# Performance work log

Measured on AMD Instinct MI355X. Metric: run time of the kernel, lower is better.

Reference implementation:

```python
import jax, jax.numpy as jnp
from jax import lax
import numpy as np

D_MODEL = 1024
BATCH = 8
SEQ = 4096
DEPTH = 1

MEM_LEN = 256
D_MIX = D_MODEL
DSA_HEADS = 8
DSA_HEAD_DIM = 64
IDX_HEADS = 8
IDX_DIM = 32
TOPK_MAX = 256
Q_BLOCK = 128
GLA_HEADS = 4
GLA_DK = 64
GLA_DV = 128
GLA_GATE_RANK = 16
GLA_GATE_TEMP = 16.0
GLA_CHUNK = 64
ROPE_THETA = 500000.0
ROPE_FRACTION = 4
XATTN_HEADS = 4
XATTN_HEAD_DIM = D_MODEL // XATTN_HEADS
PEER_N_KEYS = 128
PEER_N_EXPERTS = PEER_N_KEYS * PEER_N_KEYS
PEER_HEADS = 8
PEER_D_KEY = 256
PEER_TOPK = 16
PEER_BLOCK = 128
LN_EPS = 1e-5
RMS_EPS = 1e-6
DEEPNORM_ALPHA = (2.0 * DEPTH) ** 0.25
DEEPNORM_BETA = (8.0 * DEPTH) ** -0.25
IN_SPLITS = (
    DSA_HEADS * DSA_HEAD_DIM,
    DSA_HEADS * DSA_HEAD_DIM,
    DSA_HEADS * DSA_HEAD_DIM,
    IDX_HEADS * IDX_DIM,
    IDX_DIM,
    IDX_HEADS,
    GLA_HEADS * GLA_DK,
    GLA_HEADS * GLA_DK,
    GLA_HEADS * GLA_DV,
    GLA_GATE_RANK,
    GLA_HEADS * GLA_DV,
)
IN_IS_VALUE = (False, False, True, False, False, False, False, False, True, False, False)
IN_WIDTH = sum(IN_SPLITS)


def layer_norm(x, g, b):
    xf = x.astype(jnp.float32)
    mu = jnp.mean(xf, axis=-1, keepdims=True)
    var = jnp.mean(jnp.square(xf - mu), axis=-1, keepdims=True)
    return ((xf - mu) * lax.rsqrt(var + LN_EPS) * g.astype(jnp.float32) + b.astype(jnp.float32)).astype(x.dtype)


def rms_norm(x, g):
    xf = x.astype(jnp.float32)
    return xf * lax.rsqrt(jnp.mean(jnp.square(xf), axis=-1, keepdims=True) + RMS_EPS) * g.astype(jnp.float32)


def rotary_partial(x, positions):
    d = x.shape[-1]
    r = d // ROPE_FRACTION
    half = r // 2
    inv_freq = ROPE_THETA ** (-jnp.arange(half, dtype=jnp.float32) / half)
    ang = positions.astype(jnp.float32)[..., None] * inv_freq
    cos = jnp.cos(ang)[:, :, None, :]
    sin = jnp.sin(ang)[:, :, None, :]
    xf = x.astype(jnp.float32)
    x1, x2, x_pass = xf[..., :half], xf[..., half:r], xf[..., r:]
    out = jnp.concatenate([x1 * cos - x2 * sin, x2 * cos + x1 * sin, x_pass], axis=-1)
    return out.astype(x.dtype)


def dsa_attention(q, k, v, q_idx, k_idx, w_idx):
    B, S = q.shape[0], q.shape[1]
    n_sel = min(TOPK_MAX, S // 4)
    nb = S // Q_BLOCK

    def to_blocks(a):
        return jnp.moveaxis(a.reshape((B, nb, Q_BLOCK) + a.shape[2:]), 1, 0)

    k_idx_f = k_idx.astype(jnp.float32)
    key_pos = jnp.arange(S)
    b_ix = jnp.arange(B)[:, None, None]
    idx_scale = IDX_DIM ** -0.5
    w_scale = IDX_HEADS ** -0.5
    attn_scale = DSA_HEAD_DIM ** -0.5

    def block(args):
        blk, qb, qib, wb = args
        q_pos = blk * Q_BLOCK + jnp.arange(Q_BLOCK)
        causal = key_pos[None, :] <= q_pos[:, None]
        dots = jnp.einsum('bqhd,bsd->bqhs', qib.astype(jnp.float32), k_idx_f) * idx_scale
        score = jnp.einsum('bqh,bqhs->bqs', wb.astype(jnp.float32) * w_scale, jax.nn.relu(dots))
        score = jnp.where(causal[None], score, -jnp.inf)
        _, sel = lax.top_k(score, n_sel)
        valid = sel <= q_pos[None, :, None]
        k_sel = k[b_ix, sel]
        v_sel = v[b_ix, sel]
        logits = jnp.einsum('bqhd,bqkhd->bqhk', qb.astype(jnp.float32), k_sel.astype(jnp.float32)) * attn_scale
        logits = jnp.where(valid[:, :, None, :], logits, -jnp.inf)
        p = jax.nn.softmax(logits, axis=-1)
        return jnp.einsum('bqhk,bqkhd->bqhd', p.astype(v.dtype), v_sel)

    outs = lax.map(block, (jnp.arange(nb), to_blocks(q), to_blocks(q_idx), to_blocks(w_idx)))
    return jnp.moveaxis(outs, 0, 1).reshape(B, S, DSA_HEADS * DSA_HEAD_DIM)


def gla_chunked(q, k, v, log_a):
    B, S, H, dk = q.shape
    dv = v.shape[-1]
    C = GLA_CHUNK
    N = S // C

    def chunks(a):
        return a.astype(jnp.float32).reshape(B, N, C, H, a.shape[-1]).transpose(0, 3, 1, 2, 4)

    qc = chunks(q) * dk ** -0.5
    kc, vc, ac = chunks(k), chunks(v), chunks(log_a)
    bcum = jnp.cumsum(ac, axis=3)
    b_last = bcum[:, :, :, -1:, :]
    q_dec = qc * jnp.exp(bcum)
    k_inv = kc * jnp.exp(-bcum)
    k_to_end = kc * jnp.exp(b_last - bcum)
    causal = jnp.tril(jnp.ones((C, C), dtype=bool))
    attn = jnp.where(causal, jnp.einsum('bhncd,bhnsd->bhncs', q_dec, k_inv), 0.0)
    o_intra = jnp.einsum('bhncs,bhnse->bhnce', attn, vc)
    chunk_kv = jnp.einsum('bhnsd,bhnse->bhnde', k_to_end, vc)
    chunk_decay = jnp.exp(b_last[:, :, :, 0, :])

    def step(state, inp):
        decay, kv = inp
        return decay[..., None] * state + kv, state

    init = jnp.zeros((B, H, dk, dv), jnp.float32)
    _, prev = lax.scan(step, init, (jnp.moveaxis(chunk_decay, 2, 0), jnp.moveaxis(chunk_kv, 2, 0)))
    prev = jnp.moveaxis(prev, 0, 2)
    o_inter = jnp.einsum('bhncd,bhnde->bhnce', q_dec, prev)
    return (o_intra + o_inter).transpose(0, 2, 3, 1, 4).reshape(B, S, H, dv)


def hybrid_mixer(x, positions, w_in, gate_up, gate_bias, norm_g, w_out):
    B, S, _ = x.shape
    proj = jnp.einsum('bsd,de->bse', x, w_in)
    splits = np.cumsum(IN_SPLITS)[:-1].tolist()
    (q, k, v, q_idx, k_idx, w_idx, g_q, g_k, g_v, g_lr, g_r) = jnp.split(proj, splits, axis=-1)

    def heads(a, n):
        return a.reshape(B, S, n, a.shape[-1] // n)

    q = rotary_partial(heads(q, DSA_HEADS), positions)
    k = rotary_partial(heads(k, DSA_HEADS), positions)
    q_idx = rotary_partial(heads(q_idx, IDX_HEADS), positions)
    k_idx = rotary_partial(k_idx[:, :, None, :], positions)[:, :, 0, :]
    y_dsa = dsa_attention(q, k, heads(v, DSA_HEADS), q_idx, k_idx, w_idx)

    log_a = jax.nn.log_sigmoid((g_lr @ gate_up + gate_bias).astype(jnp.float32)) / GLA_GATE_TEMP
    o = gla_chunked(heads(g_q, GLA_HEADS), heads(g_k, GLA_HEADS), heads(g_v, GLA_HEADS),
                    log_a.reshape(B, S, GLA_HEADS, GLA_DK))
    o = rms_norm(o, norm_g).reshape(B, S, GLA_HEADS * GLA_DV).astype(x.dtype)
    y_gla = o * jax.nn.silu(g_r)

    y = jnp.concatenate([y_dsa, y_gla], axis=-1)
    return y @ w_out


def memory_cross_attention(x, mem, w_q, w_k, w_v, w_o):
    B, S, _ = x.shape
    M = mem.shape[1]
    q = (x @ w_q).reshape(B, S, XATTN_HEADS, XATTN_HEAD_DIM)
    k = (mem @ w_k).reshape(B, M, XATTN_HEADS, XATTN_HEAD_DIM)
    v = (mem @ w_v).reshape(B, M, XATTN_HEADS, XATTN_HEAD_DIM)
    logits = jnp.einsum('bshd,bmhd->bhsm', q.astype(jnp.float32), k.astype(jnp.float32)) * XATTN_HEAD_DIM ** -0.5
    p = jax.nn.softmax(logits, axis=-1).astype(v.dtype)
    o = jnp.einsum('bhsm,bmhd->bshd', p, v).reshape(B, S, D_MODEL)
    return o @ w_o


def peer(x, w_query, sub_keys_1, sub_keys_2, expert_down, expert_up):
    B, S, D = x.shape
    half = PEER_D_KEY // 2
    q = (x @ w_query).reshape(B, S, PEER_HEADS, PEER_D_KEY).astype(jnp.float32)
    s1 = jnp.einsum('bshd,nd->bshn', q[..., :half], sub_keys_1.astype(jnp.float32))
    s2 = jnp.einsum('bshd,nd->bshn', q[..., half:], sub_keys_2.astype(jnp.float32))
    v1, i1 = lax.top_k(s1, PEER_TOPK)
    v2, i2 = lax.top_k(s2, PEER_TOPK)
    n_cand = PEER_TOPK * PEER_TOPK
    cand = (v1[..., :, None] + v2[..., None, :]).reshape(B, S, PEER_HEADS, n_cand)
    cand_idx = (i1[..., :, None] * PEER_N_KEYS + i2[..., None, :]).reshape(B, S, PEER_HEADS, n_cand)
    top_s, pos = lax.top_k(cand, PEER_TOPK)
    experts = jnp.take_along_axis(cand_idx, pos, axis=-1)
    gates = jax.nn.softmax(top_s, axis=-1)

    T = B * S
    nb = T // PEER_BLOCK
    hk = PEER_HEADS * PEER_TOPK
    xb = x.reshape(nb, PEER_BLOCK, D)
    eb = experts.reshape(nb, PEER_BLOCK, hk)
    gb = gates.reshape(nb, PEER_BLOCK, hk)

    def block(args):
        xt, et, gt = args
        u = expert_down[et]
        act = jax.nn.gelu(jnp.einsum('td,tkd->tk', xt, u).astype(jnp.float32), approximate=False)
        vv = expert_up[et]
        return jnp.einsum('tk,tkd->td', (gt * act).astype(xt.dtype), vv)

    y = lax.map(block, (xb, eb, gb))
    return y.reshape(B, S, D)


def setup_inputs(seed: int = 0) -> dict:
    key = jax.random.key(seed)
    ks = jax.random.split(key, 24)
    f32 = jnp.float32
    nrm = lambda k, shape, scale: jax.random.normal(k, shape, f32) * scale
    col_scale = jnp.concatenate([jnp.full((n,), DEEPNORM_BETA if is_v else 1.0, f32)
                                 for n, is_v in zip(IN_SPLITS, IN_IS_VALUE)])
    return {
        "x": nrm(ks[0], (BATCH, SEQ, D_MODEL), 1.0),
        "positions": jnp.broadcast_to(jnp.arange(SEQ, dtype=jnp.int32)[None, :], (BATCH, SEQ)),
        "mem": nrm(ks[1], (BATCH, MEM_LEN, D_MODEL), 1.0),
        "w_in": nrm(ks[2], (DEPTH, D_MODEL, IN_WIDTH), D_MODEL ** -0.5) * col_scale,
        "gla_gate_up": nrm(ks[3], (DEPTH, GLA_GATE_RANK, GLA_HEADS * GLA_DK), GLA_GATE_RANK ** -0.5),
        "gla_gate_bias": nrm(ks[4], (DEPTH, GLA_HEADS * GLA_DK), 0.1),
        "gla_norm_g": 1.0 + nrm(ks[5], (DEPTH, GLA_DV), 0.01),
        "w_out": nrm(ks[6], (DEPTH, D_MIX, D_MODEL), D_MIX ** -0.5) * DEEPNORM_BETA,
        "ln_mix_g": 1.0 + nrm(ks[7], (DEPTH, D_MODEL), 0.01),
        "ln_mix_b": nrm(ks[8], (DEPTH, D_MODEL), 0.01),
        "xattn_w_q": nrm(ks[9], (DEPTH, D_MODEL, D_MODEL), D_MODEL ** -0.5),
        "xattn_w_k": nrm(ks[10], (DEPTH, D_MODEL, D_MODEL), D_MODEL ** -0.5),
        "xattn_w_v": nrm(ks[11], (DEPTH, D_MODEL, D_MODEL), D_MODEL ** -0.5) * DEEPNORM_BETA,
        "xattn_w_o": nrm(ks[12], (DEPTH, D_MODEL, D_MODEL), D_MODEL ** -0.5) * DEEPNORM_BETA,
        "ln_mem_g": 1.0 + nrm(ks[13], (DEPTH, D_MODEL), 0.01),
        "ln_mem_b": nrm(ks[14], (DEPTH, D_MODEL), 0.01),
        "peer_w_query": nrm(ks[15], (DEPTH, D_MODEL, PEER_HEADS * PEER_D_KEY), D_MODEL ** -0.5),
        "peer_sub_keys_1": nrm(ks[16], (DEPTH, PEER_N_KEYS, PEER_D_KEY // 2), (PEER_D_KEY // 2) ** -0.5),
        "peer_sub_keys_2": nrm(ks[17], (DEPTH, PEER_N_KEYS, PEER_D_KEY // 2), (PEER_D_KEY // 2) ** -0.5),
        "peer_expert_down": nrm(ks[18], (DEPTH, PEER_N_EXPERTS, D_MODEL), D_MODEL ** -0.5),
        "peer_expert_up": nrm(ks[19], (DEPTH, PEER_N_EXPERTS, D_MODEL), PEER_HEADS ** -0.5) * DEEPNORM_BETA,
        "ln_ffn_g": 1.0 + nrm(ks[20], (DEPTH, D_MODEL), 0.01),
        "ln_ffn_b": nrm(ks[21], (DEPTH, D_MODEL), 0.01),
    }


def reference(x, positions, mem, w_in, gla_gate_up, gla_gate_bias, gla_norm_g, w_out,
              ln_mix_g, ln_mix_b, xattn_w_q, xattn_w_k, xattn_w_v, xattn_w_o, ln_mem_g, ln_mem_b,
              peer_w_query, peer_sub_keys_1, peer_sub_keys_2, peer_expert_down, peer_expert_up,
              ln_ffn_g, ln_ffn_b):
# ... rest of the reference not shown
```

## Files before the change

kernel.hip:

```cpp
#include <hip/hip_runtime.h>
#include <hip/hip_cooperative_groups.h>
#include <cstdio>
#include <cmath>
namespace cg = cooperative_groups;

#define DI __device__ __forceinline__
typedef short bf16x8 __attribute__((ext_vector_type(8)));
typedef short bf16x4 __attribute__((ext_vector_type(4)));
typedef float f32x16 __attribute__((ext_vector_type(16)));
typedef float f32x4 __attribute__((ext_vector_type(4)));
typedef unsigned u32x4 __attribute__((ext_vector_type(4)));
typedef unsigned u32x2 __attribute__((ext_vector_type(2)));
typedef unsigned short u16;
typedef __bf16 bf2_t __attribute__((ext_vector_type(2)));
typedef float f2_t __attribute__((ext_vector_type(2)));

#define MFMA(a, b, c) __builtin_amdgcn_mfma_f32_32x32x16_bf16((a), (b), (c), 0, 0, 0)

constexpr int T_ = 32768;
constexpr int S_ = 4096;
constexpr int TMW = 2368;
constexpr int TM_Q = 0, TM_K = 512, TM_QI = 1024, TM_KI = 1280, TM_WI = 1312, TM_GLR = 1320, TM_GQ = 1344, TM_GK = 1600, TM_GR = 1856;
constexpr int PROJ_N = 3456;
constexpr float ALPHA = 1.189207115002721f;
constexpr size_t MiB = 1024 * 1024;

constexpr size_t OFF_XB = 0;
constexpr size_t OFF_EXD = 64 * MiB;
constexpr size_t OFF_EXU = 80 * MiB;
constexpr size_t OFF_BCG = 96 * MiB;
constexpr size_t OFF_WIN = 128 * MiB;
constexpr size_t OFF_WOUT = OFF_WIN + (size_t)PROJ_N * 1024 * 2;
constexpr size_t OFF_WQ = OFF_WOUT + 2 * MiB;
constexpr size_t OFF_WK = OFF_WQ + 2 * MiB;
constexpr size_t OFF_WV = OFF_WK + 2 * MiB;
constexpr size_t OFF_WO = OFF_WV + 2 * MiB;
constexpr size_t OFF_WPQ = OFF_WO + 2 * MiB;
constexpr size_t OFF_MEMB = 152 * MiB;
constexpr size_t OFF_MEMK = 156 * MiB;
constexpr size_t OFF_MEMVT = 160 * MiB;
constexpr size_t OFF_THR = 164 * MiB;
constexpr size_t OFF_SK = OFF_THR + 256 * 1024;
constexpr size_t OFF_DECAY = OFF_SK + 128 * 1024;
constexpr size_t OFF_ESC = 165 * MiB;
constexpr size_t OFF_TM = 168 * MiB;
constexpr size_t OFF_VT = 316 * MiB;
constexpr size_t OFF_KFR = 476 * MiB;
constexpr size_t OFF_GVT = 348 * MiB;
constexpr size_t OFF_KVT = 380 * MiB;
constexpr size_t OFF_PREV = 444 * MiB;
constexpr size_t OFF_H = 168 * MiB;
constexpr size_t OFF_HB = 296 * MiB;
constexpr size_t OFF_QX = 360 * MiB;
constexpr size_t OFF_OX = 424 * MiB;
constexpr size_t OFF_EIDX = 0;
constexpr size_t OFF_GATE = 16 * MiB;
constexpr size_t OFF_COEF = 32 * MiB;

struct Params {
  const float* x; const int* positions; const float* mem; const float* w_in;
  const float* gate_up; const float* gate_bias; const float* norm_g; const float* w_out;
  const float* ln_mix_g; const float* ln_mix_b;
  const float* wq; const float* wk; const float* wv; const float* wo;
  const float* ln_mem_g; const float* ln_mem_b;
  const float* w_pq; const float* sk1; const float* sk2; const float* ex_down; const float* ex_up;
  const float* ln_ffn_g; const float* ln_ffn_b;
  float* out; char* ws;
};

DI unsigned pk_bf16(float a, float b) {
  f2_t v = {a, b};
  bf2_t r = __builtin_convertvector(v, bf2_t);
  return __builtin_bit_cast(unsigned, r);
}
DI u16 f2bf(float a) { return (u16)(pk_bf16(a, 0.f) & 0xffffu); }
DI float bf2f(u16 u) { return __uint_as_float(((unsigned)u) << 16); }
DI float bflo(unsigned u) { return __uint_as_float(u << 16); }
DI float bfhi(unsigned u) { return __uint_as_float(u & 0xffff0000u); }
DI int crow(int i, int h) { return (i & 3) + 8 * (i >> 2) + 4 * h; }
DI bf16x8 ldg8(const u16* p) { return *reinterpret_cast<const bf16x8*>(p); }
DI bf16x8 pack8(float a0, float a1, float a2, float a3, float a4, float a5, float a6, float a7) {
  u32x4 r; r[0] = pk_bf16(a0, a1); r[1] = pk_bf16(a2, a3); r[2] = pk_bf16(a4, a5); r[3] = pk_bf16(a6, a7);
  return __builtin_bit_cast(bf16x8, r);
}
DI bf16x8 cat44(bf16x4 lo, bf16x4 hi) { return __builtin_shufflevector(lo, hi, 0, 1, 2, 3, 4, 5, 6, 7); }
DI void st4bf(u16* p, float a, float b, float c, float d) {
  u32x2 v; v[0] = pk_bf16(a, b); v[1] = pk_bf16(c, d);
  *reinterpret_cast<u32x2*>(p) = v;
}
DI float wave_sum(float v) {
#pragma unroll
  for (int d = 32; d >= 1; d >>= 1) v += __shfl_xor(v, d);
  return v;
}
DI void sincos_rad(float ang, float& s, float& c) {
  constexpr float C_hi = (float)0.15915494309189535;
  constexpr float C_lo = (float)(0.15915494309189535 - (double)C_hi);
  float k = rintf(ang * C_hi);
  float f = fmaf(ang, C_hi, -k);
  f = fmaf(ang, C_lo, f);
  s = __builtin_amdgcn_sinf(f);
  c = __builtin_amdgcn_cosf(f);
}
DI unsigned fkey(float s) {
  unsigned u = __float_as_uint(s + 0.0f);
  return (u & 0x80000000u) ? ~u : (u | 0x80000000u);
}
DI f32x16 zero16() { f32x16 z; for (int i = 0; i < 16; ++i) z[i] = 0.f; return z; }

DI int win_src_col(int n) {
  if (n < 1832) return n;
  if (n < 1848) return 2856 + (n - 1832);
  if (n < 1856) return -1;
  if (n < 2880) return n - 24;
  if (n < 3392) return n - 8;
  return -1;
}

DI void cvt_stream(const float* __restrict__ src, u16* __restrict__ dst, size_t n, size_t gtid, size_t gn) {
  size_t n8 = n / 8;
  for (size_t i = gtid; i < n8; i += gn) {
    f32x4 a = *reinterpret_cast<const f32x4*>(src + i * 8);
    f32x4 b = *reinterpret_cast<const f32x4*>(src + i * 8 + 4);
    u32x4 r; r[0] = pk_bf16(a[0], a[1]); r[1] = pk_bf16(a[2], a[3]); r[2] = pk_bf16(b[0], b[1]); r[3] = pk_bf16(b[2], b[3]);
    *reinterpret_cast<u32x4*>(dst + i * 8) = r;
  }
}

template <bool MAPPED>
DI void transpose_tile(const float* __restrict__ W, int ldn, u16* __restrict__ Wt, int k0, int n0, float* tile) {
  const int tid = threadIdx.x;
  {
    int nn = n0 + (tid & 63);
    int c = MAPPED ? win_src_col(nn) : nn;
#pragma unroll
    for (int rr = 0; rr < 8; ++rr) {
      int kk = (tid >> 6) + 8 * rr;
      float v = (c >= 0) ? W[(size_t)(k0 + kk) * ldn + c] : 0.f;
      tile[kk * 65 + (tid & 63)] = v;
    }
  }
  __syncthreads();
#pragma unroll
  for (int rr = 0; rr < 8; ++rr) {
    int nn = (tid >> 6) + 8 * rr;
    int kk = tid & 63;
    Wt[(size_t)(n0 + nn) * 1024 + k0 + kk] = f2bf(tile[kk * 65 + nn]);
  }
  __syncthreads();
}

DI void phase_prep(const Params& p, char* smem) {
  const size_t gtid = (size_t)blockIdx.x * blockDim.x + threadIdx.x;
  const size_t gn = (size_t)gridDim.x * blockDim.x;
  char* ws = p.ws;
  cvt_stream(p.x, (u16*)(ws + OFF_XB), (size_t)T_ * 1024, gtid, gn);
  cvt_stream(p.mem, (u16*)(ws + OFF_MEMB), (size_t)2048 * 1024, gtid, gn);
  {
    const int lane = threadIdx.x & 63;
    const int gw = (int)(gtid >> 6), nw = (int)(gn >> 6);
    for (int r = gw; r < 2 * 16384; r += nw) {
      const int tbl = r >> 14, row = r & 16383;
      const float* src = (tbl ? p.ex_up : p.ex_down) + (size_t)row * 1024 + lane * 16;
      f32x4 v[4]; float mx = 0.f;
#pragma unroll
      for (int c = 0; c < 4; ++c) {
        v[c] = *reinterpret_cast<const f32x4*>(src + c * 4);
#pragma unroll
        for (int k = 0; k < 4; ++k) mx = fmaxf(mx, fabsf(v[c][k]));
      }
#pragma unroll
      for (int d = 32; d >= 1; d >>= 1) mx = fmaxf(mx, __shfl_xor(mx, d));
      float sc = (mx > 0.f) ? exp2f(floorf(log2f(224.f / mx))) : 1.f;
      u32x4 o;
#pragma unroll
      for (int c = 0; c < 4; ++c) {
        int t = __builtin_amdgcn_cvt_pk_fp8_f32(v[c][0] * sc, v[c][1] * sc, 0, false);
        t = __builtin_amdgcn_cvt_pk_fp8_f32(v[c][2] * sc, v[c][3] * sc, t, true);
        o[c] = (unsigned)t;
      }
      *reinterpret_cast<u32x4*>(ws + (tbl ? OFF_EXU : OFF_EXD) + (size_t)row * 1024 + lane * 16) = o;
      if (lane == 0) ((float*)(ws + OFF_ESC))[r] = 1.f / sc;
    }
  }
  cvt_stream(p.sk1, (u16*)(ws + OFF_SK), (size_t)128 * 128, gtid, gn);
  cvt_stream(p.sk2, (u16*)(ws + OFF_SK) + 128 * 128, (size_t)128 * 128, gtid, gn);
  float* tile = (float*)smem;
  const int n_win = 54 * 16, n_sq = 256, n_pq = 512;
  const int total = n_win + 5 * n_sq + n_pq;
  for (int t = blockIdx.x; t < total; t += gridDim.x) {
    if (t < n_win) {
      transpose_tile<true>(p.w_in, 3384, (u16*)(ws + OFF_WIN), (t & 15) * 64, (t >> 4) * 64, tile);
    } else if (t < n_win + 5 * n_sq) {
      int u = t - n_win; int which = u >> 8; int r = u & 255;
      const float* W = which == 0 ? p.w_out : which == 1 ? p.wq : which == 2 ? p.wk : which == 3 ? p.wv : p.wo;
      size_t off = which == 0 ? OFF_WOUT : which == 1 ? OFF_WQ : which == 2 ? OFF_WK : which == 3 ? OFF_WV : OFF_WO;
      transpose_tile<false>(W, 1024, (u16*)(ws + off), (r & 15) * 64, (r >> 4) * 64, tile);
    } else {
      int r = t - n_win - 5 * n_sq;
      transpose_tile<false>(p.w_pq, 2048, (u16*)(ws + OFF_WPQ), (r & 15) * 64, (r >> 4) * 64, tile);
    }
  }
}

#define WAIT_V(n) asm volatile("s_waitcnt vmcnt(%0)" ::"n"(n) : "memory")
#define RAW_BARRIER() do { asm volatile("s_waitcnt lgkmcnt(0)" ::: "memory"); __builtin_amdgcn_s_barrier(); asm volatile("" ::: "memory"); } while (0)
constexpr int G_STAGE = 384 * 128;
DI void gemm_tile(const u16* __restrict__ X, int ldx, const u16* __restrict__ Wt, int ldw, int K, char* smem,
                  f32x16 (&acc)[2][2]) {
  const int tid = threadIdx.x, lane = tid & 63, wave = tid >> 6;
  const int fw = wave & 1, tq = wave >> 1, lr = lane & 31, lh = lane >> 5;
#pragma unroll
  for (int a = 0; a < 2; ++a)
#pragma unroll
    for (int b = 0; b < 2; ++b) acc[a][b] = zero16();
  const int nk = K / 64;
  const u16* src[6];
#pragma unroll
  for (int i = 0; i < 6; ++i) {
    const int R = 8 * (wave + 8 * i) + (lane >> 3);
    const int c = (lane & 7) ^ ((R >> 1) & 7);
    src[i] = (i < 4) ? (X + (size_t)R * ldx + c * 8) : (Wt + (size_t)(R - 256) * ldw + c * 8);
  }
#define GLDS_STAGE(slot, kt) do { _Pragma("unroll") for (int i = 0; i < 6; ++i) \
    __builtin_amdgcn_global_load_lds((const unsigned*)(src[i] + (kt) * 64), (__attribute__((address_space(3))) unsigned*)(smem + (slot) * G_STAGE + (wave + 8 * i) * 1024), 16, 0, 0); } while (0)
  int offA[2], offB[2], xa[2], xb[2];
#pragma unroll
  for (int ft = 0; ft < 2; ++ft) { const int R = 256 + fw * 64 + ft * 32 + lr; offA[ft] = R * 128; xa[ft] = (R >> 1) & 7; }
#pragma unroll
  for (int tt = 0; tt < 2; ++tt) { const int R = tq * 64 + tt * 32 + lr; offB[tt] = R * 128; xb[tt] = (R >> 1) & 7; }
  GLDS_STAGE(0, 0); GLDS_STAGE(1, 1); WAIT_V(6); RAW_BARRIER();
  int cur = 0;
  for (int kt = 0; kt < nk; ++kt) {
    const int nxt = (cur >= 1) ? cur - 1 : 2;
    if (kt + 2 < nk) GLDS_STAGE(nxt, kt + 2);
    __builtin_amdgcn_sched_barrier(0);
    const char* st = smem + cur * G_STAGE;
#pragma unroll
    for (int ks = 0; ks < 4; ++ks) {
      bf16x8 a[2], b[2];
#pragma unroll
      for (int ft = 0; ft < 2; ++ft) a[ft] = *reinterpret_cast<const bf16x8*>(st + offA[ft] + (((ks * 2 + lh) ^ xa[ft]) << 4));
#pragma unroll
      for (int tt = 0; tt < 2; ++tt) b[tt] = *reinterpret_cast<const bf16x8*>(st + offB[tt] + (((ks * 2 + lh) ^ xb[tt]) << 4));
#pragma unroll
      for (int ft = 0; ft < 2; ++ft)
#pragma unroll
        for (int tt = 0; tt < 2; ++tt) acc[ft][tt] = MFMA(a[ft], b[tt], acc[ft][tt]);
    }
    if (kt + 2 < nk) { WAIT_V(6); } else { WAIT_V(0); }
    RAW_BARRIER();
    cur = (cur == 2) ? 0 : cur + 1;
  }
#undef GLDS_STAGE
}

DI void store_tm_rows(f32x16 (&acc)[2][2], char* smem, u16* tm, int tokbase, int col) {
  const int lane = threadIdx.x & 63, wave = threadIdx.x >> 6, lr = lane & 31, lh = lane >> 5;
  float* wl = (float*)(smem + wave * 17408);
#pragma unroll
  for (int tt = 0; tt < 2; ++tt)
#pragma unroll
    for (int ft = 0; ft < 2; ++ft)
#pragma unroll
      for (int g = 0; g < 4; ++g) {
        f32x4 v = {acc[ft][tt][4 * g], acc[ft][tt][4 * g + 1], acc[ft][tt][4 * g + 2], acc[ft][tt][4 * g + 3]};
        *reinterpret_cast<f32x4*>(wl + (tt * 32 + lr) * 68 + ft * 32 + 8 * g + 4 * lh) = v;
      }
  const int ch = lane & 15, r0 = lane >> 4;
#pragma unroll 4
  for (int k = 0; k < 16; ++k) {
    const int row = r0 + 4 * k;
    f32x4 v = *reinterpret_cast<const f32x4*>(wl + row * 68 + ch * 4);
    st4bf(tm + (size_t)(tokbase + row) * TMW + col + ch * 4, v[0], v[1], v[2], v[3]);
  }
}

DI void epi_inproj(const Params& p, int tok0, int f0, f32x16 (&acc)[2][2], char* smem) {
  const int tid = threadIdx.x, lane = tid & 63, wave = tid >> 6;
  const int fw = wave & 1, tq = wave >> 1, lr = lane & 31, lh = lane >> 5;
  const int fbase = f0 + fw * 64;
  if (fbase >= 3392) return;
  u16* tm = (u16*)(p.ws + OFF_TM);
  int tmcol = -1;
#pragma unroll
  for (int tt = 0; tt < 2; ++tt) {
    const int tok = tok0 + tq * 64 + tt * 32 + lr;
    const float posf = (float)p.positions[tok];
    const int bb = tok >> 12, ss = tok & 4095;
    if (fbase < 1024) {
#pragma unroll
      for (int r = 0; r < 4; ++r) {
        float j = (float)(4 * lh + r);
        float inv = exp2f(-j * (18.931568569324174f / 8.0f));
        float sn, cs; sincos_rad(posf * inv, sn, cs);
        float x1 = acc[0][tt][r], x2 = acc[0][tt][r + 4];
        acc[0][tt][r] = x1 * cs - x2 * sn;
        acc[0][tt][r + 4] = x2 * cs + x1 * sn;
      }
      if (fbase < 512) {
        tmcol = fbase;
      } else {
        u16* kfr = (u16*)(p.ws + OFF_KFR);
        const int head = (fbase - 512) >> 6, gt = ss >> 5;
#pragma unroll
        for (int ft = 0; ft < 2; ++ft)
#pragma unroll
          for (int g = 0; g < 4; ++g) {
            const int ks = ft * 2 + (g >> 1), lane2 = (g & 1) * 32 + lr;
            st4bf(kfr + ((((size_t)(bb * 8 + head) * 128 + gt) * 4 + ks) * 64 + lane2) * 8 + 4 * lh, acc[ft][tt][4 * g], acc[ft][tt][4 * g + 1], acc[ft][tt][4 * g + 2], acc[ft][tt][4 * g + 3]);
          }
      }
    } else if (fbase < 1536) {
      u16* vfr = (u16*)(p.ws + OFF_VT);
      const int head = (fbase - 1024) >> 6, gt = ss >> 5;
      const int s = lr >> 4, r16 = lr & 15, j = 4 * (r16 >> 3) + (r16 & 3), lh2 = (r16 >> 2) & 1;
#pragma unroll
      for (int ft = 0; ft < 2; ++ft)
#pragma unroll
        for (int i = 0; i < 16; ++i) {
          const int lane2 = lh2 * 32 + crow(i, lh);
          vfr[((((((size_t)(bb * 8 + head) * 128 + gt) * 2 + ft) * 2 + s) * 64 + lane2) * 8) + j] = f2bf(acc[ft][tt][i]);
        }
    } else if (fbase >= 2368 && fbase < 2880) {
      u16* vt = (u16*)(p.ws + OFF_GVT);
      const int fo = fbase - 2368;
#pragma unroll
      for (int ft = 0; ft < 2; ++ft)
#pragma unroll
        for (int i = 0; i < 16; ++i) {
          int feat = fo + ft * 32 + crow(i, lh);
          vt[((size_t)bb * 512 + feat) * 4096 + ss] = f2bf(acc[ft][tt][i]);
        }
    } else {
      if (fbase < 1856) {
#pragma unroll
        for (int ft = 0; ft < 2; ++ft) {
          const bool rot = (fbase < 1792) || (ft == 0);
#pragma unroll
          for (int r = 0; r < 4; ++r) {
            float v = acc[ft][tt][r];
            float o = __shfl_xor(v, 32);
            float inv = exp2f(-(float)r * (18.931568569324174f / 4.0f));
            float sn, cs; sincos_rad(posf * inv, sn, cs);
            float res = (lh == 0) ? (v * cs - o * sn) : (v * cs + o * sn);
            acc[ft][tt][r] = rot ? res : v;
          }
        }
        tmcol = fbase - 512;
      } else if (fbase < 2368) {
        tmcol = fbase - 512;
      } else {
        tmcol = fbase - 1024;
      }
    }
  }
  if (tmcol >= 0) store_tm_rows(acc, smem, tm, tok0 + tq * 64, tmcol);
}

DI void phase_inproj(const Params& p, char* smem) {
  const int n_in = 128 * 27;
  const int total = n_in + 128;
  const u16* xb = (const u16*)(p.ws + OFF_XB);
  const u16* memb = (const u16*)(p.ws + OFF_MEMB);
  const int tid = threadIdx.x, lane = tid & 63, wave = tid >> 6;
  const int fw = wave & 1, tq = wave >> 1, lr = lane & 31, lh = lane >> 5;
  for (int t = blockIdx.x; t < total; t += gridDim.x) {
    f32x16 acc[2][2];
    if (t < n_in) {
      int mt = t / 27, nt = t % 27;
      gemm_tile(xb + (size_t)mt * 256 * 1024, 1024, (const u16*)(p.ws + OFF_WIN) + (size_t)nt * 128 * 1024, 1024, 1024, smem, acc);
      epi_inproj(p, mt * 256, nt * 128, acc, smem);
      __syncthreads();
    } else {
      int u = t - n_in; int which = u >> 6; int r = u & 63; int mt = r >> 3, nt = r & 7;
      const u16* W = (const u16*)(p.ws + (which == 0 ? OFF_WK : OFF_WV));
      gemm_tile(memb + (size_t)mt * 256 * 1024, 1024, W + (size_t)nt * 128 * 1024, 1024, 1024, smem, acc);
#pragma unroll
      for (int tt = 0; tt < 2; ++tt) {
        const int tok = mt * 256 + tq * 64 + tt * 32 + lr;
        const int bb = tok >> 8, mm = tok & 255, hh = nt >> 1, kt = mm >> 5;
        if (which == 0) {
          u16* mk = (u16*)(p.ws + OFF_MEMK);
#pragma unroll
          for (int ft = 0; ft < 2; ++ft)
#pragma unroll
            for (int g = 0; g < 4; ++g) {
              const int ks = (nt & 1) * 8 + fw * 4 + ft * 2 + (g >> 1), lane2 = (g & 1) * 32 + lr;
              st4bf(mk + ((((size_t)(bb * 4 + hh) * 8 + kt) * 16 + ks) * 64 + lane2) * 8 + 4 * lh, acc[ft][tt][4 * g], acc[ft][tt][4 * g + 1], acc[ft][tt][4 * g + 2], acc[ft][tt][4 * g + 3]);
            }
        } else {
          u16* mv = (u16*)(p.ws + OFF_MEMVT);
          const int s = lr >> 4, r16 = lr & 15, j = 4 * (r16 >> 3) + (r16 & 3), lh2 = (r16 >> 2) & 1;
#pragma unroll
          for (int ft = 0; ft < 2; ++ft) {
            const int dt = (nt & 1) * 4 + fw * 2 + ft;
#pragma unroll
            for (int i = 0; i < 16; ++i) {
              const int lane2 = lh2 * 32 + crow(i, lh);
              mv[((((((size_t)(bb * 4 + hh) * 8 + dt) * 8 + kt) * 2 + s) * 64 + lane2) * 8) + j] = f2bf(acc[ft][tt][i]);
            }
          }
        }
      }
    }
  }
}

DI void idx_scores(const bf16x8 (&qf)[8][2], const float (&wq)[8], bf16x8 k0, bf16x8 k1, float (&sc)[16]) {
#pragma unroll
  for (int i = 0; i < 16; ++i) sc[i] = 0.f;
#pragma unroll
  for (int hd = 0; hd < 8; ++hd) {
    f32x16 a = zero16();
    a = MFMA(k0, qf[hd][0], a);
    a = MFMA(k1, qf[hd][1], a);
#pragma unroll
    for (int i = 0; i < 16; ++i) sc[i] = fmaf(wq[hd], fmaxf(a[i], 0.f), sc[i]);
  }
}

DI void load_idx_q(const u16* tm, int tok, int lh, bf16x8 (&qf)[8][2], float (&wq)[8]) {
  const u16* row = tm + (size_t)tok * TMW;
#pragma unroll
  for (int hd = 0; hd < 8; ++hd)
#pragma unroll
    for (int ks = 0; ks < 2; ++ks) qf[hd][ks] = ldg8(row + TM_QI + hd * 32 + ks * 16 + lh * 8);
  bf16x8 w8 = ldg8(row + TM_WI);
#pragma unroll
  for (int hd = 0; hd < 8; ++hd) wq[hd] = bf2f((u16)w8[hd]) * 0.0625f;
}

DI int wave_incl_scan(int v, int lane) {
#pragma unroll
  for (int d = 1; d < 64; d <<= 1) {
    int t = __shfl_up(v, d);
    if (lane >= d) v += t;
  }
  return v;
}

DI void dsa_thr_item(const Params& p, int b, int qblk, char* smem) {
  unsigned* hist = (unsigned*)smem;
  unsigned* pref = (unsigned*)(smem + 32768);
  int* rank = (int*)(smem + 32768 + 128);
  const u16* tm = (const u16*)(p.ws + OFF_TM);
  const int tid = threadIdx.x, lane = tid & 63, wave = tid >> 6, lr = lane & 31, lh = lane >> 5;
  const int q0 = qblk * 32;
  u16* qi = (u16*)(smem + 33280);
  for (int i = tid; i < 32 * 32; i += 512) {
    int q = i >> 5, ch = i & 31;
    *reinterpret_cast<u32x4*>(qi + q * 296 + ch * 8) = *reinterpret_cast<const u32x4*>(tm + (size_t)(b * S_ + q0 + q) * TMW + TM_QI + ch * 8);
  }
  float wq[8];
  {
    bf16x8 w8 = ldg8(tm + (size_t)(b * S_ + q0 + lr) * TMW + TM_WI);
#pragma unroll
    for (int hd = 0; hd < 8; ++hd) wq[hd] = bf2f((u16)w8[hd]) * 0.0625f;
  }
  __syncthreads();
  for (int i = tid; i < 32 * 32; i += 512) {
    const int q = i >> 5, d = i & 31;
    float acc = 0.f;
#pragma unroll
    for (int hd = 0; hd < 8; ++hd) acc = fmaf(bf2f(tm[(size_t)(b * S_ + q0 + q) * TMW + TM_WI + hd]) * 0.0625f, bf2f(qi[q * 296 + hd * 32 + d]), acc);
    qi[q * 296 + 256 + d] = f2bf(acc);
  }
  const u16* qil = qi + lr * 296 + lh * 8;
  if (tid < 32) { pref[tid] = 0u; rank[tid] = min(256, q0 + tid + 1); }
  for (int pass = 0; pass < 4; ++pass) {
    for (int i = tid; i < 8192; i += 512) hist[i] = 0u;
    __syncthreads();
    const int shift = 24 - 8 * pass;
    const unsigned mypref = pref[lr];
    const u16* kib = tm + (size_t)(b * S_ + lr) * TMW + TM_KI + lh * 8;
    bf16x8 kn0, kn1;
    {
      const int kt0 = min(wave, qblk);
      kn0 = ldg8(kib + (size_t)(kt0 * 32) * TMW); kn1 = ldg8(kib + (size_t)(kt0 * 32) * TMW + 16);
    }
    for (int kt = wave; kt <= qblk; kt += 8) {
      const bf16x8 k0 = kn0, k1 = kn1;
      {
        const int ktn = min(kt + 8, qblk);
        kn0 = ldg8(kib + (size_t)(ktn * 32) * TMW); kn1 = ldg8(kib + (size_t)(ktn * 32) * TMW + 16);
      }
      float sc[16];
      {
        f32x16 a = zero16();
        a = MFMA(k0, *reinterpret_cast<const bf16x8*>(qil + 256), a);
        a = MFMA(k1, *reinterpret_cast<const bf16x8*>(qil + 256 + 16), a);
#pragma unroll
        for (int i = 0; i < 16; ++i) sc[i] = 0.5f * a[i];
      }
#pragma unroll
      for (int hd = 0; hd < 8; ++hd) {
        f32x16 a = zero16();
        a = MFMA(k0, *reinterpret_cast<const bf16x8*>(qil + hd * 32), a);
        a = MFMA(k1, *reinterpret_cast<const bf16x8*>(qil + hd * 32 + 16), a);
        const float wh = 0.5f * wq[hd];
#pragma unroll
        for (int i = 0; i < 16; ++i) sc[i] = fmaf(fabsf(a[i]), wh, sc[i]);
      }
#pragma unroll
      for (int i = 0; i < 16; ++i) {
        int kp = kt * 32 + crow(i, lh);
        unsigned ky = fkey(sc[i]);
        unsigned hi = (ky >> shift);
        if (kp <= q0 + lr && (hi >> 8) == mypref) atomicAdd(&hist[(hi & 255u) * 32 + lr], 1u);
      }
    }
    __syncthreads();
#pragma unroll 1
    for (int qq = 0; qq < 4; ++qq) {
      const int q = wave * 4 + qq;
      const int rk = rank[q];
      int c[4];
#pragma unroll
      for (int j = 0; j < 4; ++j) c[j] = (int)hist[(255 - 4 * lane - j) * 32 + q];
      int s = c[0] + c[1] + c[2] + c[3];
      int P = wave_incl_scan(s, lane);
      int excl = P - s;
      if (P >= rk && excl < rk) {
        int cum = excl; int bin = 0; int nr = 1; bool found = false;
#pragma unroll
        for (int j = 0; j < 4; ++j) {
          if (!found && cum + c[j] >= rk) { bin = 255 - 4 * lane - j; nr = rk - cum; found = true; }
          if (!found) cum += c[j];
        }
        pref[q] = (pref[q] << 8) | (unsigned)bin;
        rank[q] = nr;
      }
    }
    __syncthreads();
  }
  if (tid < 32) ((unsigned*)(p.ws + OFF_THR))[b * S_ + q0 + tid] = pref[tid];
  __syncthreads();
}

DI void dsa_attn_item(const Params& p, int b, int qblk, char* smem) {
  u16* maskbuf = (u16*)smem;
  u16* qi = (u16*)(smem + 4096);
  const u16* tm = (const u16*)(p.ws + OFF_TM);
  const u16* vfr = (const u16*)(p.ws + OFF_VT) + ((size_t)(b * 8 + (threadIdx.x >> 6)) * 128) * 2048 + (threadIdx.x & 63) * 8;
  const u16* kfr = (const u16*)(p.ws + OFF_KFR) + ((size_t)(b * 8 + (threadIdx.x >> 6)) * 128) * 2048 + (threadIdx.x & 63) * 8;
  const unsigned* thr = (const unsigned*)(p.ws + OFF_THR);
  const int tid = threadIdx.x, lane = tid & 63, wave = tid >> 6, lr = lane & 31, lh = lane >> 5;
  const int q0 = qblk * 32;
  const int head = wave;
  const int qtok = b * S_ + q0 + lr;
  bf16x8 Qf[4];
#pragma unroll
  for (int ks = 0; ks < 4; ++ks) {
    bf16x8 raw = ldg8(tm + (size_t)qtok * TMW + TM_Q + head * 64 + ks * 16 + lh * 8);
    float f[8];
#pragma unroll
    for (int j = 0; j < 8; ++j) f[j] = bf2f((u16)raw[j]) * 0.125f;
    Qf[ks] = pack8(f[0], f[1], f[2], f[3], f[4], f[5], f[6], f[7]);
  }
  f32x16 O[2];
  O[0] = zero16(); O[1] = zero16();
  float mrun = -INFINITY, lrun = 0.f;
  const unsigned thrq = thr[qtok];
  const int nchunks = (q0 + 31) / 256 + 1;
  for (int i = tid; i < 32 * 32; i += 512) {
    int q = i >> 5, ch = i & 31;
    *reinterpret_cast<u32x4*>(qi + q * 296 + ch * 8) = *reinterpret_cast<const u32x4*>(tm + (size_t)(b * S_ + q0 + q) * TMW + TM_QI + ch * 8);
  }
  float* wqs = (float*)(smem + 4096 + 32 * 296 * 2);
  if (tid < 256) wqs[tid] = bf2f(tm[(size_t)(b * S_ + q0 + (tid & 31)) * TMW + TM_WI + (tid >> 5)]) * 0.0625f;
  __syncthreads();
  for (int i = tid; i < 32 * 32; i += 512) {
    const int q = i >> 5, d = i & 31;
    float acc = 0.f;
#pragma unroll
    for (int hd = 0; hd < 8; ++hd) acc = fmaf(bf2f(tm[(size_t)(b * S_ + q0 + q) * TMW + TM_WI + hd]) * 0.0625f, bf2f(qi[q * 296 + hd * 32 + d]), acc);
    qi[q * 296 + 256 + d] = f2bf(acc);
  }
  __syncthreads();
  const u16* qil = qi + lr * 296 + lh * 8;
  const u16* kibase = tm + (size_t)(b * S_ + lr) * TMW + TM_KI + lh * 8;
  bf16x8 Kf[4], Kn[4];
#pragma unroll
  for (int ks = 0; ks < 4; ++ks) Kf[ks] = ldg8(kfr + ks * 512);
  bf16x8 Vf[2][2], Vn[2][2];
#pragma unroll
  for (int dt = 0; dt < 2; ++dt)
#pragma unroll
    for (int s = 0; s < 2; ++s) Vf[dt][s] = ldg8(vfr + (dt * 2 + s) * 512);
  bf16x8 ki0, ki1;
  {
    const int kt0 = min(wave, qblk);
    ki0 = ldg8(kibase + (size_t)(kt0 * 32) * TMW); ki1 = ldg8(kibase + (size_t)(kt0 * 32) * TMW + 16);
  }
  for (int c = 0; c < nchunks; ++c) {
    const int buf = c & 1;
    {
      const int key0 = (c * 8 + wave) * 32;
      unsigned bits = 0u;
      const bf16x8 k0 = ki0, k1 = ki1;
      {
        const int ktn = min((c + 1) * 8 + wave, qblk);
        ki0 = ldg8(kibase + (size_t)(ktn * 32) * TMW); ki1 = ldg8(kibase + (size_t)(ktn * 32) * TMW + 16);
      }
      if (key0 <= q0 + 31) {
        float sc[16];
        {
          f32x16 a = zero16();
          a = MFMA(k0, *reinterpret_cast<const bf16x8*>(qil + 256), a);
          a = MFMA(k1, *reinterpret_cast<const bf16x8*>(qil + 256 + 16), a);
#pragma unroll
          for (int i = 0; i < 16; ++i) sc[i] = 0.5f * a[i];
        }
#pragma unroll 2
        for (int hd = 0; hd < 8; ++hd) {
          f32x16 a = zero16();
          a = MFMA(k0, *reinterpret_cast<const bf16x8*>(qil + hd * 32), a);
          a = MFMA(k1, *reinterpret_cast<const bf16x8*>(qil + hd * 32 + 16), a);
          const float wh = 0.5f * wqs[hd * 32 + lr];
#pragma unroll
          for (int i = 0; i < 16; ++i) sc[i] = fmaf(fabsf(a[i]), wh, sc[i]);
        }
        __builtin_amdgcn_sched_barrier(0);
#pragma unroll
        for (int i = 0; i < 16; ++i) {
          int kp = key0 + crow(i, lh);
          if (kp <= q0 + lr && fkey(sc[i]) >= thrq) bits |= (1u << i);
        }
      }
      maskbuf[(buf * 8 + wave) * 64 + lane] = (u16)bits;
    }
    __syncthreads();
#pragma unroll 1
    for (int t8 = 0; t8 < 8; ++t8) {
      const int g = c * 8 + t8;
      if (g > qblk) break;
      {
        const int gn = min(g + 1, qblk);
        const u16* kr = kfr + (size_t)gn * 2048;
#pragma unroll
        for (int ks = 0; ks < 4; ++ks) Kn[ks] = ldg8(kr + ks * 512);
#pragma unroll
        for (int dt = 0; dt < 2; ++dt)
#pragma unroll
          for (int s = 0; s < 2; ++s) Vn[dt][s] = ldg8(vfr + (size_t)gn * 2048 + (dt * 2 + s) * 512);
      }

      const unsigned bits = maskbuf[(buf * 8 + t8) * 64 + lane];
      f32x16 Sx = zero16();
#pragma unroll
      for (int ks = 0; ks < 4; ++ks) Sx = MFMA(Kf[ks], Qf[ks], Sx);
      float mt = -INFINITY;
#pragma unroll
      for (int i = 0; i < 16; ++i) mt = ((bits >> i) & 1u) ? fmaxf(mt, Sx[i]) : mt;
      mt = fmaxf(mt, __shfl_xor(mt, 32));
      const float mnew = fmaxf(mrun, mt);
      const float msafe = (mnew == -INFINITY) ? 0.f : mnew;
      const float alpha = __expf(mrun - msafe);
      float pv[16]; float ps = 0.f;
#pragma unroll
      for (int i = 0; i < 16; ++i) { pv[i] = ((bits >> i) & 1u) ? __expf(Sx[i] - msafe) : 0.f; ps += pv[i]; }
      lrun = lrun * alpha + ps;
      mrun = mnew;
      if (__builtin_amdgcn_ballot_w64(alpha != 1.f) != 0ull) {
#pragma unroll
        for (int dt = 0; dt < 2; ++dt)
#pragma unroll
          for (int i = 0; i < 16; ++i) O[dt][i] *= alpha;
      }
      bf16x8 Pf[2];
#pragma unroll
      for (int s = 0; s < 2; ++s) Pf[s] = pack8(pv[8 * s], pv[8 * s + 1], pv[8 * s + 2], pv[8 * s + 3], pv[8 * s + 4], pv[8 * s + 5], pv[8 * s + 6], pv[8 * s + 7]);
#pragma unroll
      for (int dt = 0; dt < 2; ++dt)
#pragma unroll
        for (int s = 0; s < 2; ++s) O[dt] = MFMA(Vf[dt][s], Pf[s], O[dt]);
#pragma unroll
      for (int ks = 0; ks < 4; ++ks) Kf[ks] = Kn[ks];
#pragma unroll
      for (int dt = 0; dt < 2; ++dt)
#pragma unroll
        for (int s = 0; s < 2; ++s) Vf[dt][s] = Vn[dt][s];
    }
  }
  u16* y = (u16*)(p.ws + OFF_XB);
  {
    float lt = lrun + __shfl_xor(lrun, 32);
    float inv = 1.f / lt;
#pragma unroll
    for (int dt = 0; dt < 2; ++dt)
#pragma unroll
      for (int g = 0; g < 4; ++g)
        st4bf(y + (size_t)qtok * 1024 + head * 64 + dt * 32 + 8 * g + 4 * lh, O[dt][4 * g] * inv, O[dt][4 * g + 1] * inv, O[dt][4 * g + 2] * inv, O[dt][4 * g + 3] * inv);
  }
  __syncthreads();
}

DI void gla_bcum(const Params& p, int b, int h, int n, float* bc, float* glr_s, float* segtot) {
  const u16* tm = (const u16*)(p.ws + OFF_TM);
  const int tid = threadIdx.x;
  const int tok0 = b * S_ + n * 64;
  for (int i = tid; i < 1024; i += 512) glr_s[i] = bf2f(tm[(size_t)(tok0 + (i >> 4)) * TMW + TM_GLR + (i & 15)]);
  const int d = tid & 63, cgp = tid >> 6;
  float gu[16];
#pragma unroll
  for (int j = 0; j < 16; ++j) gu[j] = p.gate_up[j * 256 + h * 64 + d];
  const float bias = p.gate_bias[h * 64 + d];
  __syncthreads();
  float v[8]; float run = 0.f;
#pragma unroll
  for (int r = 0; r < 8; ++r) {
    const int c = cgp * 8 + r;
    float z = bias;
#pragma unroll
    for (int j = 0; j < 16; ++j) z = fmaf(glr_s[c * 16 + j], gu[j], z);
    float la = (fminf(z, 0.f) - log1pf(__expf(-fabsf(z)))) * 0.0625f;
    run += la; v[r] = run;
  }
  segtot[cgp * 64 + d] = run;
  __syncthreads();
  float off = 0.f;
#pragma unroll
  for (int g = 0; g < 8; ++g) off += (g < cgp) ? segtot[g * 64 + d] : 0.f;
#pragma unroll
  for (int r = 0; r < 8; ++r) bc[(cgp * 8 + r) * 64 + d] = off + v[r];
  __syncthreads();
}

DI void gla_g1_item(const Params& p, int item, char* smem) {
  float* bc = (float*)smem;
  float* glr_s = (float*)(smem + 16384);
  float* segtot = (float*)(smem + 20480);
  u16* KeT = (u16*)(smem + 22528);
  const int b = item >> 8, h = (item >> 6) & 3, n = item & 63;
  const u16* tm = (const u16*)(p.ws + OFF_TM);
  const u16* gvT = (const u16*)(p.ws + OFF_GVT);
  const int tid = threadIdx.x, lane = tid & 63, wave = tid >> 6, lr = lane & 31, lh = lane >> 5;
  const int tok0 = b * S_ + n * 64;
  u16 kraw[8];
  {
    const int d = tid & 63, cgp = tid >> 6;
#pragma unroll
    for (int r = 0; r < 8; ++r) kraw[r] = tm[(size_t)(tok0 + cgp * 8 + r) * TMW + TM_GK + h * 64 + d];
  }
  bf16x8 afr[4];
  {
    const int et = wave & 3;
    const u16* arow = gvT + ((size_t)b * 512 + h * 128 + et * 32 + lr) * 4096 + n * 64 + lh * 8;
#pragma unroll
    for (int ks = 0; ks < 4; ++ks) afr[ks] = ldg8(arow + ks * 16);
  }
  gla_bcum(p, b, h, n, bc, glr_s, segtot);
  {
    const int d = tid & 63, cgp = tid >> 6;
    const float blast = bc[63 * 64 + d];
    {
      float* bcg = (float*)(p.ws + OFF_BCG) + (size_t)item * 4096;
#pragma unroll
      for (int r = 0; r < 8; ++r) bcg[(cgp * 8 + r) * 64 + d] = bc[(cgp * 8 + r) * 64 + d];
    }
    float f[8];
#pragma unroll
    for (int r = 0; r < 8; ++r) {
      const int c = cgp * 8 + r;
      float kv = bf2f(kraw[r]);
      f[r] = kv * __expf(blast - bc[c * 64 + d]);
    }
    *reinterpret_cast<bf16x8*>(KeT + d * 72 + cgp * 8) = pack8(f[0], f[1], f[2], f[3], f[4], f[5], f[6], f[7]);
    if (cgp == 0) ((float*)(p.ws + OFF_DECAY))[item * 64 + d] = __expf(blast);
  }
  __syncthreads();
  {
    const int et = wave & 3, dtl = wave >> 2;
    f32x16 acc = zero16();
#pragma unroll
    for (int ks = 0; ks < 4; ++ks) {
      bf16x8 a = afr[ks];
      bf16x8 bb = *reinterpret_cast<const bf16x8*>(KeT + (dtl * 32 + lr) * 72 + ks * 16 + lh * 8);
      acc = MFMA(a, bb, acc);
    }
    float* kvT = (float*)(p.ws + OFF_KVT);
#pragma unroll
    for (int i = 0; i < 16; ++i) kvT[((size_t)item * 128 + et * 32 + crow(i, lh)) * 64 + dtl * 32 + lr] = acc[i];
  }
  __syncthreads();
}

DI void gla_scan(const Params& p) {
  const float* kvT = (const float*)(p.ws + OFF_KVT);
  const float* decay = (const float*)(p.ws + OFF_DECAY);
  u16* prev = (u16*)(p.ws + OFF_PREV);
  const int gtid = blockIdx.x * blockDim.x + threadIdx.x;
  const int gn = gridDim.x * blockDim.x;
  for (int u = gtid; u < 32 * 2048; u += gn) {
    const int bh = u >> 11, rem = u & 2047, e = rem >> 4, d4 = (rem & 15) * 4;
    f32x4 st = {0.f, 0.f, 0.f, 0.f};
#pragma unroll 4
    for (int n = 0; n < 64; ++n) {
      const int item = bh * 64 + n;
      st4bf(prev + ((size_t)item * 128 + e) * 64 + d4, st[0], st[1], st[2], st[3]);
      f32x4 dc = *reinterpret_cast<const f32x4*>(decay + item * 64 + d4);
      f32x4 kv = *reinterpret_cast<const f32x4*>(kvT + ((size_t)item * 128 + e) * 64 + d4);
      st = dc * st + kv;
    }
  }
}

DI void gla_g3_item(const Params& p, int item, char* smem) {
  float* red = (float*)smem;
  const int b = item >> 8, h = (item >> 6) & 3, n = item & 63;
  const u16* tm = (const u16*)(p.ws + OFF_TM);
  const u16* gvT = (const u16*)(p.ws + OFF_GVT);
  const u16* prev = (const u16*)(p.ws + OFF_PREV);
  const float* bcg = (const float*)(p.ws + OFF_BCG) + (size_t)item * 4096;
// ... 588 lines not shown
```

Baseline: 3.634 ms.

## Store indexer keys in MFMA fragment layout and streamline DSA scoring softmax

Result: faster. 3.561 ms (-2.0%).

```diff
diff --git a/kernel.hip b/kernel.hip
--- a/kernel.hip
+++ b/kernel.hip
@@ -36,6 +36,7 @@
 constexpr size_t OFF_WV = OFF_WK + 2 * MiB;
 constexpr size_t OFF_WO = OFF_WV + 2 * MiB;
 constexpr size_t OFF_WPQ = OFF_WO + 2 * MiB;
+constexpr size_t OFF_KIF = 149 * MiB;
 constexpr size_t OFF_MEMB = 152 * MiB;
 constexpr size_t OFF_MEMK = 156 * MiB;
 constexpr size_t OFF_MEMVT = 160 * MiB;
@@ -103,8 +104,8 @@
   c = __builtin_amdgcn_cosf(f);
 }
 DI unsigned fkey(float s) {
-  unsigned u = __float_as_uint(s + 0.0f);
-  return (u & 0x80000000u) ? ~u : (u | 0x80000000u);
+  const unsigned u = __float_as_uint(s);
+  return u ^ ((unsigned)((int)u >> 31) | 0x80000000u);
 }
 DI f32x16 zero16() { f32x16 z; for (int i = 0; i < 16; ++i) z[i] = 0.f; return z; }
 
@@ -348,6 +349,15 @@
           }
         }
         tmcol = fbase - 512;
+        if (fbase == 1792) {
+          u16* kif = (u16*)(p.ws + OFF_KIF);
+          const int gt = ss >> 5;
+#pragma unroll
+          for (int g = 0; g < 4; ++g) {
+            const int ks = g >> 1, lane2 = (g & 1) * 32 + lr;
+            st4bf(kif + ((((size_t)bb * 128 + gt) * 2 + ks) * 64 + lane2) * 8 + 4 * lh, acc[0][tt][4 * g], acc[0][tt][4 * g + 1], acc[0][tt][4 * g + 2], acc[0][tt][4 * g + 3]);
+          }
+        }
       } else if (fbase < 2368) {
         tmcol = fbase - 512;
       } else {
@@ -473,17 +483,17 @@
     __syncthreads();
     const int shift = 24 - 8 * pass;
     const unsigned mypref = pref[lr];
-    const u16* kib = tm + (size_t)(b * S_ + lr) * TMW + TM_KI + lh * 8;
+    const u16* kib = (const u16*)(p.ws + OFF_KIF) + (size_t)b * 128 * 1024 + lane * 8;
     bf16x8 kn0, kn1;
     {
       const int kt0 = min(wave, qblk);
-      kn0 = ldg8(kib + (size_t)(kt0 * 32) * TMW); kn1 = ldg8(kib + (size_t)(kt0 * 32) * TMW + 16);
+      kn0 = ldg8(kib + (size_t)kt0 * 1024); kn1 = ldg8(kib + (size_t)kt0 * 1024 + 512);
     }
     for (int kt = wave; kt <= qblk; kt += 8) {
       const bf16x8 k0 = kn0, k1 = kn1;
       {
         const int ktn = min(kt + 8, qblk);
-        kn0 = ldg8(kib + (size_t)(ktn * 32) * TMW); kn1 = ldg8(kib + (size_t)(ktn * 32) * TMW + 16);
+        kn0 = ldg8(kib + (size_t)ktn * 1024); kn1 = ldg8(kib + (size_t)ktn * 1024 + 512);
       }
       float sc[16];
       {
@@ -491,23 +501,32 @@
         a = MFMA(k0, *reinterpret_cast<const bf16x8*>(qil + 256), a);
         a = MFMA(k1, *reinterpret_cast<const bf16x8*>(qil + 256 + 16), a);
 #pragma unroll
-        for (int i = 0; i < 16; ++i) sc[i] = 0.5f * a[i];
+        for (int i = 0; i < 16; ++i) sc[i] = a[i];
       }
 #pragma unroll
       for (int hd = 0; hd < 8; ++hd) {
         f32x16 a = zero16();
         a = MFMA(k0, *reinterpret_cast<const bf16x8*>(qil + hd * 32), a);
         a = MFMA(k1, *reinterpret_cast<const bf16x8*>(qil + hd * 32 + 16), a);
-        const float wh = 0.5f * wq[hd];
+        const float wh = wq[hd];
 #pragma unroll
         for (int i = 0; i < 16; ++i) sc[i] = fmaf(fabsf(a[i]), wh, sc[i]);
       }
-#pragma unroll
-      for (int i = 0; i < 16; ++i) {
-        int kp = kt * 32 + crow(i, lh);
-        unsigned ky = fkey(sc[i]);
-        unsigned hi = (ky >> shift);
-        if (kp <= q0 + lr && (hi >> 8) == mypref) atomicAdd(&hist[(hi & 255u) * 32 + lr], 1u);
+      if (kt == qblk) {
+#pragma unroll
+        for (int i = 0; i < 16; ++i) {
+          int kp = kt * 32 + crow(i, lh);
+          unsigned ky = fkey(sc[i]);
+          unsigned hi = (ky >> shift);
+          if (kp <= q0 + lr && (hi >> 8) == mypref) atomicAdd(&hist[(hi & 255u) * 32 + lr], 1u);
+        }
+      } else {
+#pragma unroll
+        for (int i = 0; i < 16; ++i) {
+          unsigned ky = fkey(sc[i]);
+          unsigned hi = (ky >> shift);
+          if ((hi >> 8) == mypref) atomicAdd(&hist[(hi & 255u) * 32 + lr], 1u);
+        }
       }
     }
     __syncthreads();
@@ -555,7 +574,7 @@
     bf16x8 raw = ldg8(tm + (size_t)qtok * TMW + TM_Q + head * 64 + ks * 16 + lh * 8);
     float f[8];
 #pragma unroll
-    for (int j = 0; j < 8; ++j) f[j] = bf2f((u16)raw[j]) * 0.125f;
+    for (int j = 0; j < 8; ++j) f[j] = bf2f((u16)raw[j]) * (0.125f * 1.4426950408889634f);
     Qf[ks] = pack8(f[0], f[1], f[2], f[3], f[4], f[5], f[6], f[7]);
   }
   f32x16 O[2];
@@ -579,7 +598,7 @@
   }
   __syncthreads();
   const u16* qil = qi + lr * 296 + lh * 8;
-  const u16* kibase = tm + (size_t)(b * S_ + lr) * TMW + TM_KI + lh * 8;
+  const u16* kibase = (const u16*)(p.ws + OFF_KIF) + (size_t)b * 128 * 1024 + lane * 8;
   bf16x8 Kf[4], Kn[4];
 #pragma unroll
   for (int ks = 0; ks < 4; ++ks) Kf[ks] = ldg8(kfr + ks * 512);
@@ -591,7 +610,7 @@
   bf16x8 ki0, ki1;
   {
     const int kt0 = min(wave, qblk);
-    ki0 = ldg8(kibase + (size_t)(kt0 * 32) * TMW); ki1 = ldg8(kibase + (size_t)(kt0 * 32) * TMW + 16);
+    ki0 = ldg8(kibase + (size_t)kt0 * 1024); ki1 = ldg8(kibase + (size_t)kt0 * 1024 + 512);
   }
   for (int c = 0; c < nchunks; ++c) {
     const int buf = c & 1;
@@ -601,7 +620,7 @@
       const bf16x8 k0 = ki0, k1 = ki1;
       {
         const int ktn = min((c + 1) * 8 + wave, qblk);
-        ki0 = ldg8(kibase + (size_t)(ktn * 32) * TMW); ki1 = ldg8(kibase + (size_t)(ktn * 32) * TMW + 16);
+        ki0 = ldg8(kibase + (size_t)ktn * 1024); ki1 = ldg8(kibase + (size_t)ktn * 1024 + 512);
       }
       if (key0 <= q0 + 31) {
         float sc[16];
@@ -610,14 +629,14 @@
           a = MFMA(k0, *reinterpret_cast<const bf16x8*>(qil + 256), a);
           a = MFMA(k1, *reinterpret_cast<const bf16x8*>(qil + 256 + 16), a);
 #pragma unroll
-          for (int i = 0; i < 16; ++i) sc[i] = 0.5f * a[i];
+          for (int i = 0; i < 16; ++i) sc[i] = a[i];
         }
 #pragma unroll 2
         for (int hd = 0; hd < 8; ++hd) {
           f32x16 a = zero16();
           a = MFMA(k0, *reinterpret_cast<const bf16x8*>(qil + hd * 32), a);
           a = MFMA(k1, *reinterpret_cast<const bf16x8*>(qil + hd * 32 + 16), a);
-          const float wh = 0.5f * wqs[hd * 32 + lr];
+          const float wh = wqs[hd * 32 + lr];
 #pragma unroll
           for (int i = 0; i < 16; ++i) sc[i] = fmaf(fabsf(a[i]), wh, sc[i]);
         }
@@ -650,16 +669,18 @@
       f32x16 Sx = zero16();
 #pragma unroll
       for (int ks = 0; ks < 4; ++ks) Sx = MFMA(Kf[ks], Qf[ks], Sx);
-      float mt = -INFINITY;
-#pragma unroll
-      for (int i = 0; i < 16; ++i) mt = ((bits >> i) & 1u) ? fmaxf(mt, Sx[i]) : mt;
+      float sm[16];
+#pragma unroll
+      for (int i = 0; i < 16; ++i) sm[i] = ((bits >> i) & 1u) ? Sx[i] : -INFINITY;
+      float mt = fmaxf(fmaxf(fmaxf(sm[0], sm[1]), fmaxf(sm[2], sm[3])), fmaxf(fmaxf(sm[4], sm[5]), fmaxf(sm[6], sm[7])));
+      mt = fmaxf(mt, fmaxf(fmaxf(fmaxf(sm[8], sm[9]), fmaxf(sm[10], sm[11])), fmaxf(fmaxf(sm[12], sm[13]), fmaxf(sm[14], sm[15]))));
       mt = fmaxf(mt, __shfl_xor(mt, 32));
       const float mnew = fmaxf(mrun, mt);
       const float msafe = (mnew == -INFINITY) ? 0.f : mnew;
-      const float alpha = __expf(mrun - msafe);
+      const float alpha = __builtin_amdgcn_exp2f(mrun - msafe);
       float pv[16]; float ps = 0.f;
 #pragma unroll
-      for (int i = 0; i < 16; ++i) { pv[i] = ((bits >> i) & 1u) ? __expf(Sx[i] - msafe) : 0.f; ps += pv[i]; }
+      for (int i = 0; i < 16; ++i) { pv[i] = __builtin_amdgcn_exp2f(sm[i] - msafe); ps += pv[i]; }
       lrun = lrun * alpha + ps;
       mrun = mnew;
       if (__builtin_amdgcn_ballot_w64(alpha != 1.f) != 0ull) {
```
